# Kernel optimization log

Measured on AMD Instinct MI355X. Metric: run time of the kernel, lower is better.

Reference implementation:

```python
"""Hybrid decoder trunk: two layers of parallel head-group token mixing (Hymba style) plus a squared-ReLU MLP.

Each layer:
  h   = RMSNorm(x)
  P   = h @ w_in      single combined input projection; its columns are partitioned into
        [conv B | conv C | conv h | ret q | ret k | ret v | ret gate | mla c_q | mla c_kv | mla k_rope]
  A   = B * dwconv3(C * h_conv)                       short gated causal convolution, 256 channels
  Rt  = swish(g) * GroupRMS(chunkwise retention)      4 heads, per-head decay gamma_h
  M   = multi-head latent attention (low-rank q / kv, decoupled rotary key, QK-norm), 8 heads
  x   = x + concat(A, Rt, M) @ w_out                  single output projection
  x   = x + relu(RMSNorm(x) @ w_mlp_in)^2 @ w_mlp_out
16 learned meta tokens are prepended before layer 1 (positions 0..15) and dropped at the end.

Inputs:  x (BATCH, SEQ, D_MODEL) float32 and per-layer parameters stacked on a leading DEPTH axis.
Output:  (BATCH, SEQ, D_MODEL).
"""
import math
import jax, jax.numpy as jnp
from jax import lax

D_MODEL = 1024
BATCH = 32
SEQ = 2048
DEPTH = 2

N_META = 16
CHUNK = 128
Q_BLOCK = 128
CONV_W = 256
CONV_K = 3
RET_HEADS = 4
RET_DK = 64
RET_DV = 64
MLA_HEADS = 8
MLA_NOPE = 64
MLA_ROPE = 32
MLA_V = 64
MLA_QK = MLA_NOPE + MLA_ROPE
Q_LORA = 256
KV_LORA = 128
MIX_OUT = CONV_W + RET_HEADS * RET_DV + MLA_HEADS * MLA_V
D_FF = 4 * D_MODEL
ROPE_BASE = 10000.0
NORM_EPS = 1e-6
IN_SIZES = (CONV_W, CONV_W, CONV_W,
            RET_HEADS * RET_DK, RET_HEADS * RET_DK, RET_HEADS * RET_DV, RET_HEADS * RET_DV,
            Q_LORA, KV_LORA, MLA_ROPE)
D_IN = sum(IN_SIZES)


def rms_norm(x, g):
    xf = x.astype(jnp.float32)
    y = xf * lax.rsqrt(jnp.mean(jnp.square(xf), axis=-1, keepdims=True) + NORM_EPS)
    return (y * g.astype(jnp.float32)).astype(x.dtype)


def rope_tables(n_pos, dim, dtype):
    inv = 1.0 / (ROPE_BASE ** (jnp.arange(0, dim, 2, dtype=jnp.float32) / dim))
    ang = jnp.arange(n_pos, dtype=jnp.float32)[:, None] * inv[None, :]
    return jnp.cos(ang).astype(dtype), jnp.sin(ang).astype(dtype)


def apply_rope(x, cos, sin):
    x1, x2 = jnp.split(x, 2, axis=-1)
    c = cos[None, :, None, :]
    s = sin[None, :, None, :]
    return jnp.concatenate([x1 * c - x2 * s, x2 * c + x1 * s], axis=-1)


def causal_dwconv(u, w):
    return lax.conv_general_dilated(
        u, w[:, None, :].astype(u.dtype), window_strides=(1,), padding=[(CONV_K - 1, 0)],
        dimension_numbers=('NWC', 'WIO', 'NWC'), feature_group_count=u.shape[-1])


def chunkwise_retention(q, k, v):
    B, T, H, dk = q.shape
    dv = v.shape[-1]
    pad = CHUNK - N_META
    f32 = jnp.float32
    padw = ((0, 0), (pad, 0), (0, 0), (0, 0))
    qp = jnp.pad(q.astype(f32), padw)
    kp = jnp.pad(k.astype(f32), padw)
    vp = jnp.pad(v.astype(f32), padw)
    n = (T + pad) // CHUNK

    def to_chunks(a):
        return a.reshape(B, n, CHUNK, H, a.shape[-1]).transpose(1, 0, 3, 2, 4)

    log_g = jnp.log1p(-jnp.exp2(-5.0 - jnp.arange(H, dtype=f32)))
    idx = jnp.arange(CHUNK, dtype=f32)
    diff = idx[:, None] - idx[None, :]
    decay = jnp.where(diff >= 0, jnp.exp(jnp.maximum(diff, 0.0)[None] * log_g[:, None, None]), 0.0)
    xi = jnp.exp((idx[None, :] + 1.0) * log_g[:, None])[..., None]
    zeta = jnp.exp((CHUNK - 1.0 - idx[None, :]) * log_g[:, None])[..., None]
    chunk_decay = jnp.exp(CHUNK * log_g)[:, None, None]

    def step(state, xs):
        qc, kc, vc = xs
        scores = jnp.einsum('bhid,bhjd->bhij', qc, kc) * decay
        inner = jnp.einsum('bhij,bhje->bhie', scores, vc)
        cross = jnp.einsum('bhid,bhde->bhie', qc, state) * xi
        new_state = chunk_decay * state + jnp.einsum('bhjd,bhje->bhde', kc * zeta, vc)
        return new_state, inner + cross

    state0 = jnp.zeros((B, H, dk, dv), f32)
    _, out = lax.scan(step, state0, (to_chunks(qp), to_chunks(kp), to_chunks(vp)))
    out = out.transpose(1, 0, 3, 2, 4).reshape(B, n * CHUNK, H, dv)[:, pad:]
    return out.astype(q.dtype)


def block_causal_attention(q, k, v):
    T = q.shape[1]
    scale = 1.0 / math.sqrt(q.shape[-1])
    bounds = [(0, N_META)] + [(s, min(s + Q_BLOCK, T)) for s in range(N_META, T, Q_BLOCK)]
    outs = []
    for s, e in bounds:
        qb, kb, vb = q[:, s:e], k[:, :e], v[:, :e]
        logits = jnp.einsum('bqhd,bkhd->bhqk', qb, kb).astype(jnp.float32) * scale
        mask = jnp.arange(e)[None, :] <= jnp.arange(s, e)[:, None]
        p = jax.nn.softmax(jnp.where(mask, logits, -jnp.inf), axis=-1).astype(vb.dtype)
        outs.append(jnp.einsum('bhqk,bkhd->bqhd', p, vb))
    return jnp.concatenate(outs, axis=1)


def hybrid_layer(x, cos_r, sin_r, cos_m, sin_m, attn_norm_g, w_in, conv_w, ret_gn_g,
                 q_norm_g, w_uq, kv_norm_g, w_ukv, q_head_norm_g, k_head_norm_g, w_out,
                 mlp_norm_g, w_mlp_in, w_mlp_out):
    B, T, _ = x.shape
    h = rms_norm(x, attn_norm_g)
    proj = h @ w_in
    offs = []
    acc = 0
    for sz in IN_SIZES[:-1]:
        acc += sz
        offs.append(acc)
    cb, cc, ch, rq, rk, rv, rg, cq, ckv, kr = jnp.split(proj, offs, axis=-1)

    y_conv = cb * causal_dwconv(cc * ch, conv_w)

    q_r = apply_rope(rq.reshape(B, T, RET_HEADS, RET_DK), cos_r, sin_r)
    k_r = apply_rope(rk.reshape(B, T, RET_HEADS, RET_DK), cos_r, sin_r) * (RET_DK ** -0.5)
    v_r = rv.reshape(B, T, RET_HEADS, RET_DV)
    o_r = rms_norm(chunkwise_retention(q_r, k_r, v_r), ret_gn_g)
    y_ret = jax.nn.silu(rg) * o_r.reshape(B, T, RET_HEADS * RET_DV)

    q_m = (rms_norm(cq, q_norm_g) @ w_uq).reshape(B, T, MLA_HEADS, MLA_QK)
    kv = (rms_norm(ckv, kv_norm_g) @ w_ukv).reshape(B, T, MLA_HEADS, MLA_NOPE + MLA_V)
    k_nope, v_m = kv[..., :MLA_NOPE], kv[..., MLA_NOPE:]
    k_rope = jnp.broadcast_to(kr[:, :, None, :], (B, T, MLA_HEADS, MLA_ROPE))
    k_m = jnp.concatenate([k_nope, k_rope], axis=-1)
    q_m = rms_norm(q_m, q_head_norm_g)
    k_m = rms_norm(k_m, k_head_norm_g)
    q_m = jnp.concatenate([q_m[..., :MLA_NOPE], apply_rope(q_m[..., MLA_NOPE:], cos_m, sin_m)], axis=-1)
    k_m = jnp.concatenate([k_m[..., :MLA_NOPE], apply_rope(k_m[..., MLA_NOPE:], cos_m, sin_m)], axis=-1)
    y_mla = block_causal_attention(q_m, k_m, v_m).reshape(B, T, MLA_HEADS * MLA_V)

    x = x + jnp.concatenate([y_conv, y_ret, y_mla], axis=-1) @ w_out

    u = rms_norm(x, mlp_norm_g) @ w_mlp_in
    return x + jnp.square(jax.nn.relu(u)) @ w_mlp_out


def setup_inputs(seed: int = 0) -> dict:
    key = jax.random.key(seed)
    ks = jax.random.split(key, 16)
    nrm = jax.random.normal

    def gain(k, shape):
        return 1.0 + 0.02 * nrm(k, shape, jnp.float32)

    return {
        "x": nrm(ks[0], (BATCH, SEQ, D_MODEL), jnp.float32),
        "meta_tokens": nrm(ks[1], (N_META, D_MODEL), jnp.float32),
        "attn_norm_g": gain(ks[2], (DEPTH, D_MODEL)),
        "w_in": nrm(ks[3], (DEPTH, D_MODEL, D_IN), jnp.float32) * D_MODEL ** -0.5,
        "conv_w": nrm(ks[4], (DEPTH, CONV_K, CONV_W), jnp.float32) * CONV_K ** -0.5,
        "ret_gn_g": gain(ks[5], (DEPTH, RET_HEADS, RET_DV)),
        "q_norm_g": gain(ks[6], (DEPTH, Q_LORA)),
        "w_uq": nrm(ks[7], (DEPTH, Q_LORA, MLA_HEADS * MLA_QK), jnp.float32) * Q_LORA ** -0.5,
        "kv_norm_g": gain(ks[8], (DEPTH, KV_LORA)),
        "w_ukv": nrm(ks[9], (DEPTH, KV_LORA, MLA_HEADS * (MLA_NOPE + MLA_V)), jnp.float32) * KV_LORA ** -0.5,
        "q_head_norm_g": gain(ks[10], (DEPTH, MLA_QK)),
        "k_head_norm_g": gain(ks[11], (DEPTH, MLA_QK)),
        "w_out": nrm(ks[12], (DEPTH, MIX_OUT, D_MODEL), jnp.float32) * MIX_OUT ** -0.5,
        "mlp_norm_g": gain(ks[13], (DEPTH, D_MODEL)),
        "w_mlp_in": nrm(ks[14], (DEPTH, D_MODEL, D_FF), jnp.float32) * D_MODEL ** -0.5,
        "w_mlp_out": nrm(ks[15], (DEPTH, D_FF, D_MODEL), jnp.float32) * D_FF ** -0.5,
    }


def reference(x, meta_tokens, attn_norm_g, w_in, conv_w, ret_gn_g, q_norm_g, w_uq, kv_norm_g,
              w_ukv, q_head_norm_g, k_head_norm_g, w_out, mlp_norm_g, w_mlp_in, w_mlp_out):
    B = x.shape[0]
    meta = jnp.broadcast_to(meta_tokens.astype(x.dtype)[None], (B, N_META, D_MODEL))
    h = jnp.concatenate([meta, x], axis=1)
    T = h.shape[1]
    cos_r, sin_r = rope_tables(T, RET_DK, h.dtype)
    cos_m, sin_m = rope_tables(T, MLA_ROPE, h.dtype)
    for l in range(DEPTH):
        h = hybrid_layer(h, cos_r, sin_r, cos_m, sin_m, attn_norm_g[l], w_in[l], conv_w[l],
                         ret_gn_g[l], q_norm_g[l], w_uq[l], kv_norm_g[l], w_ukv[l],
                         q_head_norm_g[l], k_head_norm_g[l], w_out[l], mlp_norm_g[l],
                         w_mlp_in[l], w_mlp_out[l])
    return h[:, N_META:]
```

## Files before the change

kernel.hip:

```cpp
#include <hip/hip_runtime.h>
#include <hip/hip_cooperative_groups.h>
#include <cstdio>
#include <cstdint>
#include <cmath>
namespace cg = cooperative_groups;
#ifndef MK_MULTI
#define MK_MULTI 0
#endif
namespace pg8 {
#define PG8_LAS __attribute__((address_space(3)))
typedef unsigned short bf16_t;
typedef short bf16x8 __attribute__((ext_vector_type(8)));
typedef float f32x4 __attribute__((ext_vector_type(4)));
typedef unsigned u32x4 __attribute__((ext_vector_type(4)));
typedef unsigned u32x2 __attribute__((ext_vector_type(2)));
constexpr int BM = 256, BK = 64, HALF = 128, HTB = HALF * BK * 2  , STAGE_BYTES = 8 * HTB, NXCD = 8, WGM = 8;

__host__ __device__ __forceinline__ int lds_byte(int r, int c) { const int st = (r >> 4) * 2 + (c >> 5), rr = r & 15, cc = c & 31, ob = rr * 64 + cc * 2; return st * 1024 + (ob ^ (((ob >> 9) & 1) << 5)); }
__host__ __device__ __forceinline__ void stage_rc(int b, int& R, int& C) { const int st = b / 1024, sb = b % 1024, swz = sb ^ (((sb >> 9) & 1) << 5); R = (st >> 1) * 16 + swz / 64; C = (st & 1) * 32 + (swz % 64) / 2; }
__host__ __device__ __forceinline__ int perm32(int rho) { const int n = rho >> 4, i = rho & 15; return 8 * (i >> 2) + 4 * n + (i & 3); }

__device__ __forceinline__ int lane_asm() { int l; asm volatile("v_mbcnt_lo_u32_b32 %0, -1, 0\n\tv_mbcnt_hi_u32_b32 %0, -1, %0" : "=v"(l)); return l; }
__device__ __forceinline__ int opaque_tid() { int t = threadIdx.x; asm volatile("" : "+v"(t)); return t; }
struct Unit { int pm, pn; };
// ... 172 lines not shown
            PG8_WAIT_V(6); PG8_BAR; PG8_MMA(1, 1, At, B1); PG8_BAR;
            }
        }
        if constexpr (ALIGN_EPI) { if (wr == 0) PG8_BAR; }
        if constexpr (!Epi::AFTER_DRAIN) { E(acc, cur, wr, wc, fr, fq); S.done(cur); }
        if (!has_next) break;
#pragma unroll
        for (int a = 0; a < 2; ++a)
#pragma unroll
            for (int b = 0; b < 2; ++b)
#pragma unroll
                for (int m = 0; m < 4; ++m)
#pragma unroll
                    for (int n = 0; n < 2; ++n) acc[a][b][m][n] = (f32x4){0.f, 0.f, 0.f, 0.f};
        cur = nxt; cA = nA; cB = nB; ++ui;
        if constexpr (ALIGN_EPI) { if (wr == 1) PG8_BAR; }
    }
    PG8_WAIT_V(0);
    if constexpr (!ALIGN_EPI) { if (wr == 0) PG8_BAR; }
    PG8_BAR;
    if constexpr (Epi::AFTER_DRAIN) { E.fused(acc, cur, wr, wc, fr, fq, lds, wid, lane); S.done(cur); }
#undef PG8_SA
#undef PG8_SB
#undef PG8_STAGE
#undef PG8_LDA
#undef PG8_LDB
#undef PG8_MMA
#undef PG8_WAIT_V
#undef PG8_WAIT_L
#undef PG8_BAR
#undef PG8_SCHED
}
}

#define GAS __attribute__((address_space(1)))
#define LAS __attribute__((address_space(3)))
typedef unsigned short bf16;
typedef unsigned u32x4 __attribute__((ext_vector_type(4)));
typedef unsigned u32x2 __attribute__((ext_vector_type(2)));
typedef float f32x4 __attribute__((ext_vector_type(4)));
typedef float f32x2 __attribute__((ext_vector_type(2)));
typedef short bf16x8 __attribute__((ext_vector_type(8)));
typedef float f32x16 __attribute__((ext_vector_type(16)));
constexpr int DM = 1024, BATCH = 32, SEQ = 2048, NMETA = 16, TT = SEQ + NMETA, DIN = 2208, DINP = 2304, DFF = 4096, DEPTH = 2;
constexpr int MREAL = BATCH * SEQ, MR0 = MREAL, MV = MREAL + NMETA, M = MREAL + 256;
static_assert(MREAL % 256 == 0, "row tiles");
__device__ __forceinline__ int rowof(int b, int t) { return t < NMETA ? MR0 + t : b * SEQ + (t - NMETA); }
constexpr int C_CB = 0, C_CC = 256, C_CH = 512, C_RQ = 768, C_RK = 1024, C_RV = 1280, C_RG = 1536, C_CQ = 1792, C_CKV = 2048, C_KR = 2176;
constexpr float EPS = 1e-6f;
constexpr float QSCALE = 0.10206207261596575f * 1.4426950408889634f;
constexpr size_t MiB = 1u << 20;
constexpr size_t WS_RT = 1 * MiB, WS_MT = 1 * MiB + 768 * 1024;
constexpr size_t WS_WIN = 4 * MiB, WS_WUQ = 13 * MiB, WS_WUKV = 14 * MiB, WS_WOUT = 15 * MiB, WS_W1 = 19 * MiB, WS_W2 = 35 * MiB;
constexpr size_t WS_X = 52 * MiB, WS_XN = 310 * MiB, WS_PROJ = 440 * MiB, WS_QRAW = 731 * MiB, WS_KV = 828 * MiB, WS_H = 440 * MiB, WS_SSX = 958 * MiB, WS_SSQ = 964 * MiB, WS_SSKV = 966 * MiB, WS_SQA = 968 * MiB, WS_END = 969 * MiB;
static_assert(WS_X + (size_t)M * DM * 4 <= WS_XN && WS_XN + (size_t)M * DM * 2 <= WS_PROJ && WS_PROJ + (size_t)M * DINP * 2 <= WS_QRAW && WS_QRAW + (size_t)M * 768 * 2 <= WS_KV &&
              WS_KV + (size_t)M * 1024 * 2 <= WS_SSX && WS_H + (size_t)M * DFF * 2 <= WS_SSX && WS_SSX + (size_t)M * 64 <= WS_SSQ && WS_SSQ + (size_t)M * 16 <= WS_SSKV && WS_SSKV + (size_t)M * 16 <= WS_SQA && WS_SQA + (size_t)M * 4 <= WS_END, "d_ws map");
constexpr int NWAVES = 8, LDS_BYTES = 147456, XB_LDS_OFF = 131072 + 256;

__device__ __forceinline__ unsigned f2bf(float f) { unsigned u = __builtin_bit_cast(unsigned, f); return (u + 0x7fffu + ((u >> 16) & 1u)) >> 16; }
__device__ __forceinline__ unsigned pk2(float lo, float hi) { return f2bf(lo) | (f2bf(hi) << 16); }
__device__ __forceinline__ float bflo(unsigned w) { return __uint_as_float(w << 16); }
__device__ __forceinline__ float bfhi(unsigned w) { return __uint_as_float(w & 0xffff0000u); }
__device__ __forceinline__ float bf1(bf16 h) { return __uint_as_float((unsigned)h << 16); }
__device__ __forceinline__ float dpp_add(float v, int ctrl_b1, int ctrl_4e, int ctrl_hm, int ctrl_m) { return v; }
__device__ __forceinline__ float wave_sum(float v) {
    v += __int_as_float(__builtin_amdgcn_update_dpp(0, __float_as_int(v), 0xB1, 0xF, 0xF, false));
    v += __int_as_float(__builtin_amdgcn_update_dpp(0, __float_as_int(v), 0x4E, 0xF, 0xF, false));
    v += __int_as_float(__builtin_amdgcn_update_dpp(0, __float_as_int(v), 0x141, 0xF, 0xF, false));
    v += __int_as_float(__builtin_amdgcn_update_dpp(0, __float_as_int(v), 0x140, 0xF, 0xF, false));
    return pg8::fq_sum(v);
}

namespace att {
typedef float f32x2_t __attribute__((ext_vector_type(2))); typedef __bf16 bf16x2_t __attribute__((ext_vector_type(2)));
__device__ __forceinline__ unsigned cvtpk(float lo, float hi) { f32x2_t v = {lo, hi}; bf16x2_t b = __builtin_convertvector(v, bf16x2_t); return __builtin_bit_cast(unsigned, b); }
constexpr int VP = 144;
__device__ __forceinline__ float xhalf_max(float v) { auto rr = __builtin_amdgcn_permlane32_swap(__float_as_uint(v), __float_as_uint(v), false, false); return fmaxf(__uint_as_float(rr[0]), __uint_as_float(rr[1])); }
__device__ __forceinline__ float xhalf_sum(float v) { auto rr = __builtin_amdgcn_permlane32_swap(__float_as_uint(v), __float_as_uint(v), false, false); return __uint_as_float(rr[0]) + __uint_as_float(rr[1]); }
template <int DQK, bool SM>
__device__ __forceinline__ void unit(LAS unsigned char* lds, const bf16* Q, int ldq, const bf16* K, int ldk, const bf16* V, int ldv, bf16* O, int ldo,
                                     const bf16* G, int ldg, const float* gain, float lg2, int b, int q0, int qend, const int tid_in, const float* sqa, const float* qgain, const f32x2* mtab) {
    constexpr int KP = DQK * 2 + 16, CH = DQK / 8, ND = DQK / 16, KB = 64 * KP, VB = 64 * VP, SB = KB + VB;
    int tid_o = tid_in + pg8::lane_asm();
    const int tid = tid_o, lane = tid & 63, wid = __builtin_amdgcn_readfirstlane(tid >> 6), r32 = lane & 31, hi = lane >> 5;
    const int q0w = q0 + 32 * wid, tq = q0w + r32;
    const bool wact = q0w < qend;
    bf16x8 qr[ND];
    const int qrow = rowof(b, tq < TT ? tq : TT - 1);
    { const bf16* qp = Q + (size_t)qrow * ldq + 8 * hi;
#pragma unroll
      for (int d0 = 0; d0 < ND; ++d0) qr[d0] = *(const bf16x8*)(qp + 16 * d0); }
    const int ntiles = (qend - 1) / 64 + 1;
    const int nw = wact ? ((q0w + 31) / 64 + 1 < ntiles ? (q0w + 31) / 64 + 1 : ntiles) : 0;
    const int nfull = (q0w + 1) / 64;
    const int kkey0 = tid / CH, kch0 = tid % CH; constexpr bool has2 = 64 * CH > 512;
    const int kc1 = 512 + (tid >> 1), kkey1 = kc1 / CH, kch1 = kc1 % CH, khalf = tid & 1;
    const int vkey = tid & 63, vch = tid >> 6;
    const int pr32 = (r32 & 0x13) | ((r32 & 4) << 1) | ((r32 & 8) >> 1);
    const int koff = pr32 * KP + 16 * hi, voff = KB + r32 * VP + 16 * hi;
    u32x4 kreg0A, kreg0B, vregA, vregB; u32x2 kreg1A, kreg1B;
#define ATT_LOADK(j, S) do { int r0_ = 64 * (j) + kkey0; r0_ = r0_ < TT ? r0_ : TT - 1; kreg0##S = *(const u32x4*)(K + (size_t)rowof(b, r0_) * ldk + 8 * kch0); \
        if (has2) { int r1_ = 64 * (j) + kkey1; r1_ = r1_ < TT ? r1_ : TT - 1; kreg1##S = *(const u32x2*)(K + (size_t)rowof(b, r1_) * ldk + 8 * kch1 + 4 * khalf); } } while (0)
#define ATT_LOADV(j, S) do { int rv_ = 64 * (j) + vkey; rv_ = rv_ < TT ? rv_ : TT - 1; vreg##S = *(const u32x4*)(V + (size_t)rowof(b, rv_) * ldv + 8 * vch); } while (0)
#define ATT_STOREK(so, S) do { *(LAS u32x4*)(lds + (so) + kkey0 * KP + 16 * kch0) = kreg0##S; if (has2) *(LAS u32x2*)(lds + (so) + kkey1 * KP + 16 * kch1 + 8 * khalf) = kreg1##S; } while (0)
#define ATT_STOREV(so, S) do { LAS unsigned char* vd_ = lds + (so) + KB + (8 * vch) * VP + 2 * vkey; \
        _Pragma("unroll") for (int i_ = 0; i_ < 8; ++i_) { const unsigned w_ = vreg##S[i_ >> 1]; *(LAS unsigned short*)(vd_ + i_ * VP) = (unsigned short)((i_ & 1) ? (w_ >> 16) : (w_ & 0xffffu)); } } while (0)
#define ATT_KREAD(so) do { const LAS unsigned char* kb_ = lds + (so) + koff; \
        _Pragma("unroll") for (int d0 = 0; d0 < ND; ++d0) { kf0[d0] = *(const LAS bf16x8*)(kb_ + 32 * d0); kf1[d0] = *(const LAS bf16x8*)(kb_ + 32 * KP + 32 * d0); } } while (0)
#define ATT_VREAD(so) do { const LAS unsigned char* vb_ = lds + (so) + voff; \
        _Pragma("unroll") for (int ks = 0; ks < 4; ++ks) { vf0[ks] = *(const LAS bf16x8*)(vb_ + 32 * ks); vf1[ks] = *(const LAS bf16x8*)(vb_ + 32 * VP + 32 * ks); } } while (0)
#define ATT_QKM(S0, S1) do { \
        _Pragma("unroll") for (int r_ = 0; r_ < 16; ++r_) { S0[r_] = 0.f; S1[r_] = 0.f; } \
        _Pragma("unroll") for (int d0 = 0; d0 < ND; ++d0) { \
            S0 = __builtin_amdgcn_mfma_f32_32x32x16_bf16(kf0[d0], qr[d0], S0, 0, 0, 0); S1 = __builtin_amdgcn_mfma_f32_32x32x16_bf16(kf1[d0], qr[d0], S1, 0, 0, 0); } } while (0)
#define ATT_QKI(S0, S1, so) do { const LAS unsigned char* kb_ = lds + (so) + koff; \
        _Pragma("unroll") for (int r_ = 0; r_ < 16; ++r_) { S0[r_] = 0.f; S1[r_] = 0.f; } \
        _Pragma("unroll") for (int d0 = 0; d0 < ND; ++d0) { const bf16x8 k0_ = *(const LAS bf16x8*)(kb_ + 32 * d0), k1_ = *(const LAS bf16x8*)(kb_ + 32 * KP + 32 * d0); \
            S0 = __builtin_amdgcn_mfma_f32_32x32x16_bf16(k0_, qr[d0], S0, 0, 0, 0); S1 = __builtin_amdgcn_mfma_f32_32x32x16_bf16(k1_, qr[d0], S1, 0, 0, 0); } } while (0)
#define ATT_TILE(j, so, MASK, VPRE) do { const int kbase_ = 64 * (j) + 8 * hi; \
        if (SM) { \
            if (MASK) { _Pragma("unroll") for (int r = 0; r < 16; ++r) { const int kk = kbase_ + 16 * (r >> 3) + (r & 7); if (kk > tq) s0[r] = -INFINITY; if (kk + 32 > tq) s1[r] = -INFINITY; } } \
            float mx = fmaxf(s0[0], s1[0]); \
            _Pragma("unroll") for (int r = 1; r < 16; ++r) mx = fmaxf(mx, fmaxf(s0[r], s1[r])); \
            mx = xhalf_max(mx); \
            const float mn = fmaxf(m_run, mx), alpha = __builtin_amdgcn_exp2f(m_run - mn); m_run = mn; \
            float ps = 0.f; \
            _Pragma("unroll") for (int r = 0; r < 16; ++r) { s0[r] = __builtin_amdgcn_exp2f(s0[r] - mn); s1[r] = __builtin_amdgcn_exp2f(s1[r] - mn); ps += s0[r] + s1[r]; } \
            l_run = l_run * alpha + ps; \
            _Pragma("unroll") for (int r = 0; r < 16; ++r) { o0[r] *= alpha; o1[r] *= alpha; } \
        } else { \
            const float rf0 = __builtin_amdgcn_exp2f(lg2 * (float)(tq - kbase_)), rf1 = rf0 * c32; \
            _Pragma("unroll") for (int r = 0; r < 16; ++r) { s0[r] = (s0[r] * cfac[r]) * rf0; s1[r] = (s1[r] * cfac[r]) * rf1; } \
            if (MASK) { _Pragma("unroll") for (int r = 0; r < 16; ++r) { const int kk = kbase_ + 16 * (r >> 3) + (r & 7); if (kk > tq) s0[r] = 0.f; if (kk + 32 > tq) s1[r] = 0.f; } } \
        } \
        u32x4 pw[4]; \
        _Pragma("unroll") for (int ks = 0; ks < 2; ++ks) { \
            pw[ks] = (u32x4){cvtpk(s0[8 * ks], s0[8 * ks + 1]), cvtpk(s0[8 * ks + 2], s0[8 * ks + 3]), cvtpk(s0[8 * ks + 4], s0[8 * ks + 5]), cvtpk(s0[8 * ks + 6], s0[8 * ks + 7])}; \
            pw[2 + ks] = (u32x4){cvtpk(s1[8 * ks], s1[8 * ks + 1]), cvtpk(s1[8 * ks + 2], s1[8 * ks + 3]), cvtpk(s1[8 * ks + 4], s1[8 * ks + 5]), cvtpk(s1[8 * ks + 6], s1[8 * ks + 7])}; } \
        const LAS unsigned char* vb_ = lds + (so) + voff; \
        _Pragma("unroll") for (int ks = 0; ks < 4; ++ks) { const bf16x8 pf_ = __builtin_bit_cast(bf16x8, pw[ks]); \
            const bf16x8 v0_ = (VPRE) ? vf0[ks] : *(const LAS bf16x8*)(vb_ + 32 * ks), v1_ = (VPRE) ? vf1[ks] : *(const LAS bf16x8*)(vb_ + 32 * VP + 32 * ks); \
            o0 = __builtin_amdgcn_mfma_f32_32x32x16_bf16(v0_, pf_, o0, 0, 0, 0); o1 = __builtin_amdgcn_mfma_f32_32x32x16_bf16(v1_, pf_, o1, 0, 0, 0); } } while (0)
    f32x16 o0, o1, s0, s1, t0, t1; bf16x8 kf0[ND], kf1[ND], vf0[4], vf1[4];
#pragma unroll
    for (int r = 0; r < 16; ++r) { o0[r] = 0.f; o1[r] = 0.f; s0[r] = 0.f; s1[r] = 0.f; t0[r] = 0.f; t1[r] = 0.f; }
    float m_run = -INFINITY, l_run = 0.f;
    float cfac[16]; const float c32 = SM ? 0.f : __builtin_amdgcn_exp2f(-32.f * lg2);
#pragma unroll
    for (int r = 0; r < 16; ++r) cfac[r] = SM ? 0.f : __builtin_amdgcn_exp2f(-lg2 * (float)(16 * (r >> 3) + (r & 7)));
    int so_c = 0, so_n = SB, so_nn = 2 * SB;
    ATT_LOADK(0, A); ATT_LOADV(0, A);
    if (ntiles > 1) { ATT_LOADK(1, B); ATT_LOADV(1, B); }
    if (SM) {
        const int tpos = tq < TT ? tq : TT - 1;
        float ss = 0.f;
#pragma unroll
        for (int d0 = 0; d0 < ND; ++d0) { const u32x4 w = __builtin_bit_cast(u32x4, qr[d0]);
#pragma unroll
            for (int e = 0; e < 4; ++e) { const float a0 = bflo(w[e]), a1 = bfhi(w[e]); ss += a0 * a0 + a1 * a1; } }
        ss = xhalf_sum(ss);
        const float rs = QSCALE / sqrtf(ss * (1.f / 96.f) + EPS);
#pragma unroll
        for (int d0 = 0; d0 < 4; ++d0) { const u32x4 w = __builtin_bit_cast(u32x4, qr[d0]); const f32x4 g0 = *(const f32x4*)(qgain + 16 * d0 + 8 * hi), g1 = *(const f32x4*)(qgain + 16 * d0 + 8 * hi + 4); u32x4 o;
            o[0] = cvtpk(bflo(w[0]) * rs * g0[0], bfhi(w[0]) * rs * g0[1]); o[1] = cvtpk(bflo(w[1]) * rs * g0[2], bfhi(w[1]) * rs * g0[3]);
            o[2] = cvtpk(bflo(w[2]) * rs * g1[0], bfhi(w[2]) * rs * g1[1]); o[3] = cvtpk(bflo(w[3]) * rs * g1[2], bfhi(w[3]) * rs * g1[3]);
            qr[d0] = __builtin_bit_cast(bf16x8, o); }
        { const u32x4 w1 = __builtin_bit_cast(u32x4, qr[4]), w2 = __builtin_bit_cast(u32x4, qr[5]); const f32x4* cs = (const f32x4*)(mtab + tpos * 16 + 8 * hi);
          const float* ga = qgain + 64 + 8 * hi; const float* gb = qgain + 80 + 8 * hi; u32x4 o1, o2;
#pragma unroll
          for (int e = 0; e < 4; ++e) { const f32x4 c4 = cs[e];
              const float a0 = bflo(w1[e]) * rs * ga[2 * e], a1 = bfhi(w1[e]) * rs * ga[2 * e + 1], b0 = bflo(w2[e]) * rs * gb[2 * e], b1 = bfhi(w2[e]) * rs * gb[2 * e + 1];
              o1[e] = cvtpk(a0 * c4.x - b0 * c4.y, a1 * c4.z - b1 * c4.w); o2[e] = cvtpk(b0 * c4.x + a0 * c4.y, b1 * c4.z + a1 * c4.w); }
          qr[4] = __builtin_bit_cast(bf16x8, o1); qr[5] = __builtin_bit_cast(bf16x8, o2); }
    }
    ATT_STOREK(0, A); ATT_STOREV(0, A);
    if (ntiles > 1) { ATT_STOREK(SB, B); ATT_STOREV(SB, B); }
    if (ntiles > 2) { ATT_LOADK(2, B); ATT_LOADV(2, B); }
    __syncthreads();
    if (nw > 0) ATT_QKI(s0, s1, 0);
#define ATT_ITER(J, SL, SS) do { const int j = (J); \
        if (j + 3 < ntiles) { ATT_LOADK(j + 3, SL); ATT_LOADV(j + 3, SL); } \
        if (j + 1 < nw && j < nfull) { \
// ... 41 lines not shown
            for (int db = 0; db < 2; ++db)
#pragma unroll
                for (int p = 0; p < 2; ++p) { auto rx = __builtin_amdgcn_permlane32_swap(pa[db][2 * p].x, pa[db][2 * p + 1].x, false, false); auto ry = __builtin_amdgcn_permlane32_swap(pa[db][2 * p].y, pa[db][2 * p + 1].y, false, false);
                    const u32x4 w = {rx[0], ry[0], rx[1], ry[1]}; if (tq < qend) *(u32x4*)(op + 32 * db + 16 * p) = w; }
        } else {
            float ss = 0.f;
#pragma unroll
            for (int r = 0; r < 16; ++r) ss += o0[r] * o0[r] + o1[r] * o1[r];
            ss = xhalf_sum(ss);
            const float rs = 1.0f / sqrtf(ss * (1.f / 64.f) + EPS);
            u32x2 pa[2][4];
            { const bf16* gp = G + (size_t)qrow * ldg + 4 * hi; const float* gn = gain + 4 * hi;
#pragma unroll
              for (int g = 0; g < 4; ++g) {
#pragma unroll
                  for (int db = 0; db < 2; ++db) {
                      const u32x2 gw = *(const u32x2*)(gp + 32 * db + 8 * g); const f32x4 ga = *(const f32x4*)(gn + 32 * db + 8 * g);
                      float gv[4] = {bflo(gw.x), bfhi(gw.x), bflo(gw.y), bfhi(gw.y)}; float y[4];
#pragma unroll
                      for (int e = 0; e < 4; ++e) { const float ov = db ? o1[4 * g + e] : o0[4 * g + e]; const float sg = gv[e] / (1.f + __expf(-gv[e])); y[e] = ov * rs * ga[e] * sg; }
                      pa[db][g].x = cvtpk(y[0], y[1]); pa[db][g].y = cvtpk(y[2], y[3]); } } }
            bf16* op = O + (size_t)qrow * ldo + 8 * hi;
#pragma unroll
            for (int db = 0; db < 2; ++db)
#pragma unroll
                for (int p = 0; p < 2; ++p) { auto rx = __builtin_amdgcn_permlane32_swap(pa[db][2 * p].x, pa[db][2 * p + 1].x, false, false); auto ry = __builtin_amdgcn_permlane32_swap(pa[db][2 * p].y, pa[db][2 * p + 1].y, false, false);
                    const u32x4 w = {rx[0], ry[0], rx[1], ry[1]}; if (tq < qend) *(u32x4*)(op + 32 * db + 16 * p) = w; }
        }
    }
}
}

struct Args { const float* in[16]; float* out; unsigned char* ws; int ph_lo, ph_hi; };
typedef const __attribute__((address_space(4))) Args* KArgsP;
#define RT   ((f32x2*)(ws + WS_RT))
#define MT   ((f32x2*)(ws + WS_MT))
#define WIN  ((bf16*)(ws + WS_WIN))
#define WUQ  ((bf16*)(ws + WS_WUQ))
#define WUKV ((bf16*)(ws + WS_WUKV))
#define WOUT ((bf16*)(ws + WS_WOUT))
#define W1   ((bf16*)(ws + WS_W1))
#define W2   ((bf16*)(ws + WS_W2))
#define XR   ((bf16*)(ws + WS_X))
#define XN   ((bf16*)(ws + WS_XN))
#define MIX  ((bf16*)(ws + WS_XN))
#define PROJ ((bf16*)(ws + WS_PROJ))
#define QRAW ((bf16*)(ws + WS_QRAW))
#define KVR  ((bf16*)(ws + WS_KV))
#define HB   ((bf16*)(ws + WS_H))
#define SSX  ((float*)(ws + WS_SSX))
#define SSQ  ((float*)(ws + WS_SSQ))
#define SSKV ((float*)(ws + WS_SSKV))
#define SQA  ((float*)(ws + WS_SQA))
enum { I_X = 0, I_META, I_ANG, I_WIN, I_CONVW, I_RETG, I_QNG, I_WUQ, I_KVNG, I_WUKV, I_QHG, I_KHG, I_WOUT, I_MLPG, I_W1, I_W2 };
constexpr int NPP = 7, NPHASE = 1 + NPP * DEPTH;

__device__ __forceinline__ void p0_transpose_item(const float* W, const float* gk, int K, int N, bf16* WT, LAS float* scr, int item, int lane) {
    const int nblk = N / 32, kb = item / nblk, nb = item % nblk, k0 = 64 * kb, n0 = 32 * nb;
#pragma unroll
    for (int i = 0; i < 8; ++i) { const int kk = 8 * i + (lane >> 3), q = lane & 7; const float gv = gk ? gk[k0 + kk] : 1.f;
        const f32x4 v = *(const f32x4*)(W + (size_t)(k0 + kk) * N + n0 + 4 * q); LAS float* d = scr + kk * 33 + 4 * q; d[0] = v.x * gv; d[1] = v.y * gv; d[2] = v.z * gv; d[3] = v.w * gv; }
    asm volatile("s_waitcnt lgkmcnt(0)" ::: "memory");
    const int c = lane & 7;
#pragma unroll
    for (int j = 0; j < 4; ++j) { const int n = (lane >> 3) + 8 * j; const LAS float* s = scr + (8 * c) * 33 + n;
        u32x4 o; o.x = pk2(s[0 * 33], s[1 * 33]); o.y = pk2(s[2 * 33], s[3 * 33]); o.z = pk2(s[4 * 33], s[5 * 33]); o.w = pk2(s[6 * 33], s[7 * 33]);
        *(u32x4*)(WT + (size_t)(n0 + n) * K + k0 + 8 * c) = o; }
    asm volatile("s_waitcnt lgkmcnt(0)" ::: "memory");
}
__device__ __forceinline__ void row_prep(const float* xrow, bf16* orow, float* ss16, int lane) {
    const f32x4* xr = (const f32x4*)xrow + lane;
    f32x4 v[4]; float s = 0.f;
#pragma unroll
    for (int j = 0; j < 4; ++j) { v[j] = xr[64 * j]; s += (v[j].x * v[j].x + v[j].y * v[j].y) + (v[j].z * v[j].z + v[j].w * v[j].w); }
    const float tot = wave_sum(s);
    if (lane < 16) ss16[lane] = lane == 0 ? tot : 0.f;
    unsigned long long* o8 = (unsigned long long*)orow + lane;
#pragma unroll
    for (int j = 0; j < 4; ++j) o8[64 * j] = (unsigned long long)att::cvtpk(v[j].x, v[j].y) | ((unsigned long long)att::cvtpk(v[j].z, v[j].w) << 32);
}
__device__ __forceinline__ f32x2 cossin(float ang) {
    const float n = rintf(ang * 0.15915494309189535f);
    float r = fmaf(-n, 6.28125f, ang); r = fmaf(-n, 0.0019353071795864769f, r);
    const float rev = r * 0.15915494309189535f;
    f32x2 o; o.x = __builtin_amdgcn_cosf(rev); o.y = __builtin_amdgcn_sinf(rev); return o;
}

#define XB_TMO      128
#define XB_XCNT(j)  (256  + 64 * (j))
#define XB_XSUB(j)  (1280 + 64 * (j))
#define XB_XGEN(j)  (2304 + 64 * (j))
#define XB_TOP      3328
#define XB_TOPGEN   3392
#define XCD_BAR_WORDS 3456
#define XB_SPIN_CAP (1u << 18)

__device__ __forceinline__ unsigned xb_ld(unsigned* p)              { return __hip_atomic_load(p, __ATOMIC_RELAXED, __HIP_MEMORY_SCOPE_AGENT); }
__device__ __forceinline__ unsigned xb_add(unsigned* p, unsigned v) { return __hip_atomic_fetch_add(p, v, __ATOMIC_RELAXED, __HIP_MEMORY_SCOPE_AGENT); }
__device__ __forceinline__ unsigned xb_xcc_id() { return (unsigned)__builtin_amdgcn_s_getreg((3 << 11) | 20) & 0xFu; }
#define XB_SPIN(cond, bar) do { unsigned _sp = 0; while (cond) { __builtin_amdgcn_s_sleep(1); \
    if ((++_sp & 255u) == 0u) { if (xb_ld(&(bar)[XB_TMO])) break; if (_sp > XB_SPIN_CAP) { atomicAdd(&(bar)[XB_TMO], 1u); break; } } } } while (0)

struct XcdBarrier {
    unsigned* bar; unsigned x;
    volatile LAS unsigned* st;
};
// ... 114 lines not shown
            for (int e = blockIdx.x * 512 + TID; e < TT * 32; e += G * 512) { const int t = e >> 5, i = e & 31; const float inv = exp2f(-13.287712379549449f * (float)(2 * i) * (1.f / 64.f)); RT[e] = cossin((float)t * inv); }
            for (int e = blockIdx.x * 512 + TID; e < TT * 16; e += G * 512) { const int t = e >> 4, i = e & 15; const float inv = exp2f(-13.287712379549449f * (float)(2 * i) * (1.f / 32.f)); MT[e] = cossin((float)t * inv); }
            for (int m = gw; m < MV; m += NGW) {
                const float* src = m >= MR0 ? ap->in[I_META] + (size_t)(m - MR0) * DM : ap->in[I_X] + (size_t)m * DM;
                row_prep(src, XR + (size_t)m * DM, SSX + (size_t)m * 16, LANE); }
        } else if (k == 0 || k == 1 || k == 4 || k == 5 || k == 6) {
            const int ng = k == 1 ? 2 : 1;
            for (int gi = 0; gi < ng; ++gi) {
                pg8::Gemm g; pg8::EpiAny E; E.xr = XR; E.out = ap->out; E.O = nullptr; E.ldc = 0; E.ssx = SSX; E.rs_src = nullptr; E.rs_cnt = 16; E.rs_div = 1.f / 1024.f; E.ssq = nullptr; E.sskv = nullptr;
                EpiMeta Em; Em.need_rs = 0; Em.rs_div = 1.f / 1024.f; Em.O = nullptr; Em.ldc = 0; Em.xr = XR;
                if (k == 0)      { g = pg8::Gemm{XR, WIN + (size_t)l * DINP * DM, MREAL, DINP, DM, DM}; E.mode = 0; E.perm = 1; E.O = PROJ; E.ldc = DINP; E.rs_src = SSX; E.ssq = SSQ; E.sskv = SSKV; Em.need_rs = 1; }
                else if (k == 1 && gi == 0) { g = pg8::Gemm{PROJ + C_CQ, WUQ + (size_t)l * 768 * 256, MREAL, 768, 256, DINP}; E.mode = 0; E.perm = 1; E.O = QRAW; E.ldc = 768; E.rs_src = SSQ; E.rs_cnt = 4; E.rs_div = 1.f / 256.f; Em.need_rs = 1; Em.rs_div = 1.f / 256.f; }
                else if (k == 1) { g = pg8::Gemm{PROJ + C_CKV, WUKV + (size_t)l * 1024 * 128, MREAL, 1024, 128, DINP}; E.mode = 0; E.perm = 1; E.O = KVR; E.ldc = 1024; E.rs_src = SSKV; E.rs_cnt = 4; E.rs_div = 1.f / 128.f; Em.need_rs = 1; Em.rs_div = 1.f / 128.f; }
                else if (k == 4) { g = pg8::Gemm{MIX, WOUT + (size_t)l * DM * DM, MREAL, DM, DM, DM}; E.mode = 2; E.perm = 1; }
                else if (k == 5) { g = pg8::Gemm{XR, W1 + (size_t)l * DFF * DM, MREAL, DFF, DM, DM}; E.mode = 1; E.perm = 1; E.O = HB; E.ldc = DFF; E.rs_src = SSX; Em.need_rs = 1; }
                else             { g = pg8::Gemm{HB, W2 + (size_t)l * DM * DFF, MREAL, DM, DFF, DFF}; E.mode = (l == DEPTH - 1) ? 3 : 2; E.perm = 1; }
                Em.mode = E.mode; Em.O = E.O; Em.ldc = E.ldc;
                pg8::StaticOrder S; S.init(MREAL, g.N, G, (int)blockIdx.x);
                pg8::gemm_phase<pg8::EpiAny, pg8::StaticOrder, true, true>(lds, g, S, E, wave * 64);
                if (E.mode != 3) meta_gemm(g.A + (size_t)MR0 * g.lda, g.lda, g.Bt, g.N, g.K, Em, gw, NGW, LANE);
            }
            if (k == 1) {
                const float* cw = ap->in[I_CONVW] + l * 3 * 256;
                for (int it = blockIdx.x * 512 + TID; it < MV * 32; it += G * 512) {
                    const int m = it >> 5, c = (it & 31) * 8; const int t = m >= MR0 ? m - MR0 : (m & (SEQ - 1)) + NMETA; const bf16* pr = PROJ + (size_t)m * DINP;
                    const u32x4 cbv = *(const u32x4*)(pr + C_CB + c); float a[8];
#pragma unroll
                    for (int e = 0; e < 8; ++e) a[e] = 0.f;
#pragma unroll
                    for (int j = 0; j < 3; ++j) { const int tj = t - 2 + j; if (tj >= 0) { const int mj = (m >= MR0 || tj >= NMETA) ? m - (2 - j) : MR0 + tj;
                            const bf16* p2 = PROJ + (size_t)mj * DINP; const u32x4 ccv = *(const u32x4*)(p2 + C_CC + c), chv = *(const u32x4*)(p2 + C_CH + c);
                            const f32x4 w0 = *(const f32x4*)(cw + j * 256 + c), w1 = *(const f32x4*)(cw + j * 256 + c + 4);
#pragma unroll
                            for (int e = 0; e < 4; ++e) { const float wl = e < 2 ? w0[2 * e] : w1[2 * e - 4], wh = e < 2 ? w0[2 * e + 1] : w1[2 * e - 3];
                                a[2 * e] += wl * (bflo(ccv[e]) * bflo(chv[e])); a[2 * e + 1] += wh * (bfhi(ccv[e]) * bfhi(chv[e])); } } }
                    u32x4 o;
#pragma unroll
                    for (int e = 0; e < 4; ++e) o[e] = att::cvtpk(bflo(cbv[e]) * a[2 * e], bfhi(cbv[e]) * a[2 * e + 1]);
                    *(u32x4*)(MIX + (size_t)m * DM + c) = o;
                }
                for (int it = blockIdx.x * 512 + TID; it < MV * 32; it += G * 512) {
                    const int m = it >> 5, j = it & 31, w = j >> 4, h = (j >> 2) & 3, i0 = (j & 3) * 8; const int t = m >= MR0 ? m - MR0 : (m & (SEQ - 1)) + NMETA;
                    bf16* p = PROJ + (size_t)m * DINP + (w ? C_RK : C_RQ) + 64 * h + i0; const float sc = w ? 0.125f : 1.f;
                    const u32x4 x1 = *(const u32x4*)p, x2 = *(const u32x4*)(p + 32); const f32x4* cs = (const f32x4*)(RT + t * 32 + i0);
                    u32x4 o1, o2;
#pragma unroll
                    for (int e = 0; e < 4; ++e) { const f32x4 c4 = cs[e]; const float a0 = bflo(x1[e]), a1 = bfhi(x1[e]), b0 = bflo(x2[e]), b1 = bfhi(x2[e]);
                        o1[e] = att::cvtpk((a0 * c4.x - b0 * c4.y) * sc, (a1 * c4.z - b1 * c4.w) * sc); o2[e] = att::cvtpk((b0 * c4.x + a0 * c4.y) * sc, (b1 * c4.z + a1 * c4.w) * sc); }
                    *(u32x4*)p = o1; *(u32x4*)(p + 32) = o2;
                }
            }
        } else if (k == 2) {
            const float* kg = ap->in[I_KHG] + l * 96;
            for (int it = blockIdx.x * 512 + TID; it < MV * 8; it += G * 512) {
                const int m = it >> 3, h = it & 7; const int t = m >= MR0 ? m - MR0 : (m & (SEQ - 1)) + NMETA;
                const f32x4* mt = (const f32x4*)(MT + t * 16);
                { bf16* kn = KVR + (size_t)m * 1024 + 128 * h; bf16* pr = PROJ + (size_t)m * DINP; bf16* ko = pr + 96 * h; u32x4 w[8], r[4]; float ssn = 0.f, ssr = 0.f;
#pragma unroll
                  for (int c = 0; c < 8; ++c) w[c] = *(const u32x4*)(kn + 8 * c);
#pragma unroll
                  for (int c = 0; c < 4; ++c) r[c] = *(const u32x4*)(pr + C_KR + 8 * c);
#pragma unroll
                  for (int c = 0; c < 8; ++c)
#pragma unroll
                      for (int e = 0; e < 4; ++e) { const float a0 = bflo(w[c][e]), a1 = bfhi(w[c][e]); ssn += a0 * a0 + a1 * a1; }
#pragma unroll
                  for (int c = 0; c < 4; ++c)
#pragma unroll
                      for (int e = 0; e < 4; ++e) { const float a0 = bflo(r[c][e]), a1 = bfhi(r[c][e]); ssr += a0 * a0 + a1 * a1; }
                  const float rs = 1.0f / sqrtf((ssn + ssr) * (1.f / 96.f) + EPS), rn = rs;
#pragma unroll
                  for (int c = 0; c < 8; ++c) { u32x4 o;
#pragma unroll
                      for (int e = 0; e < 4; ++e) o[e] = att::cvtpk(bflo(w[c][e]) * rn * kg[8 * c + 2 * e], bfhi(w[c][e]) * rn * kg[8 * c + 2 * e + 1]);
                      *(u32x4*)(ko + 8 * c) = o; }
#pragma unroll
                  for (int cc = 0; cc < 2; ++cc) { u32x4 o1, o2;
#pragma unroll
                      for (int e = 0; e < 4; ++e) { const int i = 8 * cc + 2 * e; const f32x4 c4 = mt[4 * cc + e];
                          const float a0 = bflo(r[cc][e]) * rs * kg[64 + i], a1 = bfhi(r[cc][e]) * rs * kg[64 + i + 1], b0 = bflo(r[2 + cc][e]) * rs * kg[80 + i], b1 = bfhi(r[2 + cc][e]) * rs * kg[80 + i + 1];
                          o1[e] = att::cvtpk(a0 * c4.x - b0 * c4.y, a1 * c4.z - b1 * c4.w); o2[e] = att::cvtpk(b0 * c4.x + a0 * c4.y, b1 * c4.z + a1 * c4.w); }
                      *(u32x4*)(ko + 64 + 8 * cc) = o1; *(u32x4*)(ko + 80 + 8 * cc) = o2; }
                }
            }
        } else {
            for (int item = blockIdx.x; item < 524; item += G) {
                if (item < 256 || (item >= 512 && item < 520)) { const bool meta = item >= 512; const int b = meta ? 0 : item >> 3, h = item & 7;
                    const bf16* Qp = QRAW + 96 * h; const bf16* Kp = PROJ + 96 * h; const bf16* Vp = KVR + 128 * h + 64; bf16* Op = MIX + 512 + 64 * h;
                    if (meta) att::unit<96, true>(lds, Qp, 768, Kp, DINP, Vp, 1024, Op, DM, nullptr, 0, nullptr, 0.f, b, 0, 16, wave * 64, SQA, ap->in[I_QHG] + l * 96, MT);
                    else for (int blk = 8; blk >= 1; --blk) { const int q0 = 16 + 256 * (blk - 1);
                        att::unit<96, true>(lds, Qp, 768, Kp, DINP, Vp, 1024, Op, DM, nullptr, 0, nullptr, 0.f, b, q0, q0 + 256, wave * 64, SQA, ap->in[I_QHG] + l * 96, MT); }
                } else { const bool meta = item >= 520; const int it = item - 256, bh = ((it >> 4) << 3) | (it & 7), hf = (it >> 3) & 1  , b = meta ? 0 : bh >> 2, h = meta ? item - 520 : bh & 3;
                    const bf16* Pp = PROJ + 64 * h; bf16* Op = MIX + 256 + 64 * h; const float* gn = ap->in[I_RETG] + l * 256 + 64 * h;
                    const float lg2 = log2f(1.0f - exp2f(-5.0f - (float)h)); const unsigned bm = hf ? 0x0CCu : 0x132u;
                    if (meta) att::unit<64, false>(lds, Pp + C_RQ, DINP, Pp + C_RK, DINP, Pp + C_RV, DINP, Op, DM, Pp + C_RG, DINP, gn, lg2, b, 0, 16, wave * 64, nullptr, nullptr, nullptr);
                    else for (int blk = 8; blk >= 1; --blk) { if (!((bm >> blk) & 1u)) continue; const int q0 = 16 + 256 * (blk - 1);
                        att::unit<64, false>(lds, Pp + C_RQ, DINP, Pp + C_RK, DINP, Pp + C_RV, DINP, Op, DM, Pp + C_RG, DINP, gn, lg2, b, q0, q0 + 256, wave * 64, nullptr, nullptr, nullptr); }
                }
            }
        }
        if (ph + 1 < hi) {
            if (lo < 0) grid.sync();
            { XcdBarrier xbar; xbar.bar = (unsigned*)ws; xbar.x = xb_xcc_id(); xbar.st = (volatile LAS unsigned*)(lds + XB_LDS_OFF); xcd_barrier(xbar); }
        }
    }
}
#undef LANE
#undef TID

extern "C" void kernel_launch(void* const* d_in, const int* in_sizes, int n_in, void* d_out, int out_size, void* d_ws, size_t ws_size, hipStream_t stream) {
    static int grid = 0;
    if (grid == 0) {
        if (n_in != 16 || out_size != MREAL * DM || ws_size < WS_END) { fprintf(stderr, "kernel_launch: unexpected shapes (n_in %d, out %d, ws %zu)\n", n_in, out_size, ws_size); grid = -1; return; }
        int dev = 0, cus = 0, per_cu = 0;
        if (hipGetDevice(&dev) != hipSuccess || hipDeviceGetAttribute(&cus, hipDeviceAttributeMultiprocessorCount, dev) != hipSuccess) { grid = -1; return; }
        if (hipFuncSetAttribute((const void*)hybrid_fwd, hipFuncAttributeMaxDynamicSharedMemorySize, LDS_BYTES) != hipSuccess) { fprintf(stderr, "kernel_launch: hipFuncSetAttribute failed\n"); grid = -1; return; }
        if (hipOccupancyMaxActiveBlocksPerMultiprocessor(&per_cu, (const void*)hybrid_fwd, NWAVES * 64, LDS_BYTES) != hipSuccess || per_cu < 1) { fprintf(stderr, "kernel_launch: occupancy query says %d\n", per_cu); per_cu = 1; }
        (void)hipGetLastError();
        grid = cus;
    }
    if (grid < 0) return;
    if (hipMemsetAsync(d_ws, 0, 16384, stream) != hipSuccess) { fprintf(stderr, "kernel_launch: hipMemsetAsync of the barrier words failed\n"); return; }
    Args a{};
    for (int i = 0; i < 16; ++i) a.in[i] = (const float*)d_in[i];
    a.out = (float*)d_out; a.ws = (unsigned char*)d_ws;
#if MK_MULTI
    for (int ph = 0; ph < NPHASE; ++ph) { a.ph_lo = ph; a.ph_hi = ph + 1; hipLaunchKernelGGL(hybrid_fwd, dim3(grid), dim3(NWAVES * 64), LDS_BYTES, stream, a); }
#else
    a.ph_lo = 0; a.ph_hi = NPHASE;
    void* kargs[] = {&a};
    const hipError_t e = hipLaunchCooperativeKernel((const void*)hybrid_fwd, dim3(grid), dim3(NWAVES * 64), kargs, LDS_BYTES, stream);
    if (e != hipSuccess) fprintf(stderr, "kernel_launch: cooperative launch failed: %s (grid %d)\n", hipGetErrorString(e), grid);
#endif
}
```

Measured before the change: 4.686 ms.

## Write MLA keys to contiguous per-head buffer and skip softmax rescale when max stable

The key-normalisation phase now writes the normalised, rotary-applied MLA keys into a new per-(batch, head) contiguous buffer (including per-batch copies of meta-token keys) instead of back into the strided projection buffer. The attention unit then loads K directly by token index with a 96-element stride, which should give denser key loads and avoids the rowof remap. Separately, online softmax now skips the alpha rescale of the output accumulators and running sum unless some lane's new max exceeds the running max by more than 8 (lazy rescaling). That saves exp and multiply work per tile but allows unnormalised exponents up to 2^8, which is a small numerical risk.

```diff
diff --git a/kernel.hip b/kernel.hip
--- a/kernel.hip
+++ b/kernel.hip
@@ -248,6 +248,7 @@
 constexpr size_t MiB = 1u << 20;
 constexpr size_t WS_RT = 1 * MiB, WS_MT = 1 * MiB + 768 * 1024;
 constexpr size_t WS_WIN = 4 * MiB, WS_WUQ = 13 * MiB, WS_WUKV = 14 * MiB, WS_WOUT = 15 * MiB, WS_W1 = 19 * MiB, WS_W2 = 35 * MiB;
+constexpr size_t WS_KM = 184 * MiB;
 constexpr size_t WS_X = 52 * MiB, WS_XN = 310 * MiB, WS_PROJ = 440 * MiB, WS_QRAW = 731 * MiB, WS_KV = 828 * MiB, WS_H = 440 * MiB, WS_SSX = 958 * MiB, WS_SSQ = 964 * MiB, WS_SSKV = 966 * MiB, WS_SQA = 968 * MiB, WS_END = 969 * MiB;
 static_assert(WS_X + (size_t)M * DM * 4 <= WS_XN && WS_XN + (size_t)M * DM * 2 <= WS_PROJ && WS_PROJ + (size_t)M * DINP * 2 <= WS_QRAW && WS_QRAW + (size_t)M * 768 * 2 <= WS_KV &&
               WS_KV + (size_t)M * 1024 * 2 <= WS_SSX && WS_H + (size_t)M * DFF * 2 <= WS_SSX && WS_SSX + (size_t)M * 64 <= WS_SSQ && WS_SSQ + (size_t)M * 16 <= WS_SSKV && WS_SSKV + (size_t)M * 16 <= WS_SQA && WS_SQA + (size_t)M * 4 <= WS_END, "d_ws map");
@@ -275,7 +276,7 @@
 __device__ __forceinline__ float xhalf_sum(float v) { auto rr = __builtin_amdgcn_permlane32_swap(__float_as_uint(v), __float_as_uint(v), false, false); return __uint_as_float(rr[0]) + __uint_as_float(rr[1]); }
 template <int DQK, bool SM>
 __device__ __forceinline__ void unit(LAS unsigned char* lds, const bf16* Q, int ldq, const bf16* K, int ldk, const bf16* V, int ldv, bf16* O, int ldo,
-                                     const bf16* G, int ldg, const float* gain, float lg2, int b, int q0, int qend, const int tid_in, const float* sqa, const float* qgain, const f32x2* mtab) {
+                                     const bf16* G, int ldg, const float* gain, float lg2, int b, int q0, int qend, const int tid_in, const float* sqa, const float* qgain, const f32x2* mtab, const int kdirect) {
     constexpr int KP = DQK * 2 + 16, CH = DQK / 8, ND = DQK / 16, KB = 64 * KP, VB = 64 * VP, SB = KB + VB;
     int tid_o = tid_in + pg8::lane_asm();
     const int tid = tid_o, lane = tid & 63, wid = __builtin_amdgcn_readfirstlane(tid >> 6), r32 = lane & 31, hi = lane >> 5;
@@ -295,8 +296,8 @@
     const int pr32 = (r32 & 0x13) | ((r32 & 4) << 1) | ((r32 & 8) >> 1);
     const int koff = pr32 * KP + 16 * hi, voff = KB + r32 * VP + 16 * hi;
     u32x4 kreg0A, kreg0B, vregA, vregB; u32x2 kreg1A, kreg1B;
-#define ATT_LOADK(j, S) do { int r0_ = 64 * (j) + kkey0; r0_ = r0_ < TT ? r0_ : TT - 1; kreg0##S = *(const u32x4*)(K + (size_t)rowof(b, r0_) * ldk + 8 * kch0); \
-        if (has2) { int r1_ = 64 * (j) + kkey1; r1_ = r1_ < TT ? r1_ : TT - 1; kreg1##S = *(const u32x2*)(K + (size_t)rowof(b, r1_) * ldk + 8 * kch1 + 4 * khalf); } } while (0)
+#define ATT_LOADK(j, S) do { int r0_ = 64 * (j) + kkey0; r0_ = r0_ < TT ? r0_ : TT - 1; kreg0##S = *(const u32x4*)(K + (size_t)(kdirect ? r0_ : rowof(b, r0_)) * ldk + 8 * kch0); \
+        if (has2) { int r1_ = 64 * (j) + kkey1; r1_ = r1_ < TT ? r1_ : TT - 1; kreg1##S = *(const u32x2*)(K + (size_t)(kdirect ? r1_ : rowof(b, r1_)) * ldk + 8 * kch1 + 4 * khalf); } } while (0)
 #define ATT_LOADV(j, S) do { int rv_ = 64 * (j) + vkey; rv_ = rv_ < TT ? rv_ : TT - 1; vreg##S = *(const u32x4*)(V + (size_t)rowof(b, rv_) * ldv + 8 * vch); } while (0)
 #define ATT_STOREK(so, S) do { *(LAS u32x4*)(lds + (so) + kkey0 * KP + 16 * kch0) = kreg0##S; if (has2) *(LAS u32x2*)(lds + (so) + kkey1 * KP + 16 * kch1 + 8 * khalf) = kreg1##S; } while (0)
 #define ATT_STOREV(so, S) do { LAS unsigned char* vd_ = lds + (so) + KB + (8 * vch) * VP + 2 * vkey; \
@@ -319,11 +320,13 @@
             float mx = fmaxf(s0[0], s1[0]); \
             _Pragma("unroll") for (int r = 1; r < 16; ++r) mx = fmaxf(mx, fmaxf(s0[r], s1[r])); \
             mx = xhalf_max(mx); \
-            const float mn = fmaxf(m_run, mx), alpha = __builtin_amdgcn_exp2f(m_run - mn); m_run = mn; \
+              \
+              \
+            if (!__all(mx - m_run <= 8.0f)) { const float mn = fmaxf(m_run, mx), alpha = __builtin_amdgcn_exp2f(m_run - mn); m_run = mn; l_run *= alpha; \
+                _Pragma("unroll") for (int r = 0; r < 16; ++r) { o0[r] *= alpha; o1[r] *= alpha; } } \
             float ps = 0.f; \
-            _Pragma("unroll") for (int r = 0; r < 16; ++r) { s0[r] = __builtin_amdgcn_exp2f(s0[r] - mn); s1[r] = __builtin_amdgcn_exp2f(s1[r] - mn); ps += s0[r] + s1[r]; } \
-            l_run = l_run * alpha + ps; \
-            _Pragma("unroll") for (int r = 0; r < 16; ++r) { o0[r] *= alpha; o1[r] *= alpha; } \
+            _Pragma("unroll") for (int r = 0; r < 16; ++r) { s0[r] = __builtin_amdgcn_exp2f(s0[r] - m_run); s1[r] = __builtin_amdgcn_exp2f(s1[r] - m_run); ps += s0[r] + s1[r]; } \
+            l_run += ps; \
         } else { \
             const float rf0 = __builtin_amdgcn_exp2f(lg2 * (float)(tq - kbase_)), rf1 = rf0 * c32; \
             _Pragma("unroll") for (int r = 0; r < 16; ++r) { s0[r] = (s0[r] * cfac[r]) * rf0; s1[r] = (s1[r] * cfac[r]) * rf1; } \
@@ -471,6 +474,7 @@
 #define SSQ  ((float*)(ws + WS_SSQ))
 #define SSKV ((float*)(ws + WS_SSKV))
 #define SQA  ((float*)(ws + WS_SQA))
+#define KM   ((bf16*)(ws + WS_KM))
 enum { I_X = 0, I_META, I_ANG, I_WIN, I_CONVW, I_RETG, I_QNG, I_WUQ, I_KVNG, I_WUKV, I_QHG, I_KHG, I_WOUT, I_MLPG, I_W1, I_W2 };
 constexpr int NPP = 7, NPHASE = 1 + NPP * DEPTH;
 
@@ -691,10 +695,11 @@
             }
         } else if (k == 2) {
             const float* kg = ap->in[I_KHG] + l * 96;
-            for (int it = blockIdx.x * 512 + TID; it < MV * 8; it += G * 512) {
-                const int m = it >> 3, h = it & 7; const int t = m >= MR0 ? m - MR0 : (m & (SEQ - 1)) + NMETA;
+            for (int it = blockIdx.x * 512 + TID; it < MREAL * 8 + BATCH * NMETA * 8; it += G * 512) {
+                const bool ismeta = it >= MREAL * 8; const int mi = it - MREAL * 8;
+                const int h = it & 7, bb = ismeta ? mi >> 7 : it >> 14, t = ismeta ? (mi >> 3) & 15 : ((it >> 3) & (SEQ - 1)) + NMETA, m = ismeta ? MR0 + t : it >> 3;
                 const f32x4* mt = (const f32x4*)(MT + t * 16);
-                { bf16* kn = KVR + (size_t)m * 1024 + 128 * h; bf16* pr = PROJ + (size_t)m * DINP; bf16* ko = pr + 96 * h; u32x4 w[8], r[4]; float ssn = 0.f, ssr = 0.f;
+                { bf16* kn = KVR + (size_t)m * 1024 + 128 * h; bf16* pr = PROJ + (size_t)m * DINP; bf16* ko = KM + ((size_t)(bb * 8 + h) * TT + t) * 96; u32x4 w[8], r[4]; float ssn = 0.f, ssr = 0.f;
 #pragma unroll
                   for (int c = 0; c < 8; ++c) w[c] = *(const u32x4*)(kn + 8 * c);
 #pragma unroll
@@ -725,16 +730,16 @@
         } else {
             for (int item = blockIdx.x; item < 524; item += G) {
                 if (item < 256 || (item >= 512 && item < 520)) { const bool meta = item >= 512; const int b = meta ? 0 : item >> 3, h = item & 7;
-                    const bf16* Qp = QRAW + 96 * h; const bf16* Kp = PROJ + 96 * h; const bf16* Vp = KVR + 128 * h + 64; bf16* Op = MIX + 512 + 64 * h;
-                    if (meta) att::unit<96, true>(lds, Qp, 768, Kp, DINP, Vp, 1024, Op, DM, nullptr, 0, nullptr, 0.f, b, 0, 16, wave * 64, SQA, ap->in[I_QHG] + l * 96, MT);
+                    const bf16* Qp = QRAW + 96 * h; const bf16* Kp = KM + (size_t)(b * 8 + h) * TT * 96; const bf16* Vp = KVR + 128 * h + 64; bf16* Op = MIX + 512 + 64 * h;
+                    if (meta) att::unit<96, true>(lds, Qp, 768, Kp, 96, Vp, 1024, Op, DM, nullptr, 0, nullptr, 0.f, b, 0, 16, wave * 64, SQA, ap->in[I_QHG] + l * 96, MT, 1);
                     else for (int blk = 8; blk >= 1; --blk) { const int q0 = 16 + 256 * (blk - 1);
-                        att::unit<96, true>(lds, Qp, 768, Kp, DINP, Vp, 1024, Op, DM, nullptr, 0, nullptr, 0.f, b, q0, q0 + 256, wave * 64, SQA, ap->in[I_QHG] + l * 96, MT); }
+                        att::unit<96, true>(lds, Qp, 768, Kp, 96, Vp, 1024, Op, DM, nullptr, 0, nullptr, 0.f, b, q0, q0 + 256, wave * 64, SQA, ap->in[I_QHG] + l * 96, MT, 1); }
                 } else { const bool meta = item >= 520; const int it = item - 256, bh = ((it >> 4) << 3) | (it & 7), hf = (it >> 3) & 1  , b = meta ? 0 : bh >> 2, h = meta ? item - 520 : bh & 3;
                     const bf16* Pp = PROJ + 64 * h; bf16* Op = MIX + 256 + 64 * h; const float* gn = ap->in[I_RETG] + l * 256 + 64 * h;
                     const float lg2 = log2f(1.0f - exp2f(-5.0f - (float)h)); const unsigned bm = hf ? 0x0CCu : 0x132u;
-                    if (meta) att::unit<64, false>(lds, Pp + C_RQ, DINP, Pp + C_RK, DINP, Pp + C_RV, DINP, Op, DM, Pp + C_RG, DINP, gn, lg2, b, 0, 16, wave * 64, nullptr, nullptr, nullptr);
+                    if (meta) att::unit<64, false>(lds, Pp + C_RQ, DINP, Pp + C_RK, DINP, Pp + C_RV, DINP, Op, DM, Pp + C_RG, DINP, gn, lg2, b, 0, 16, wave * 64, nullptr, nullptr, nullptr, 0);
                     else for (int blk = 8; blk >= 1; --blk) { if (!((bm >> blk) & 1u)) continue; const int q0 = 16 + 256 * (blk - 1);
-                        att::unit<64, false>(lds, Pp + C_RQ, DINP, Pp + C_RK, DINP, Pp + C_RV, DINP, Op, DM, Pp + C_RG, DINP, gn, lg2, b, q0, q0 + 256, wave * 64, nullptr, nullptr, nullptr); }
+                        att::unit<64, false>(lds, Pp + C_RQ, DINP, Pp + C_RK, DINP, Pp + C_RV, DINP, Op, DM, Pp + C_RG, DINP, gn, lg2, b, q0, q0 + 256, wave * 64, nullptr, nullptr, nullptr, 0); }
                 }
             }
         }
```

New measurement: 4.644 ms. Within noise of the previous version (-0.9%).
